# Kernel tuning notes

Measured on AMD Instinct MI355X. Metric: run time of the kernel, lower is better.

The kernel has to match this reference:

```python
import math
import jax
import jax.numpy as jnp
from jax import lax
import numpy as np

D_MODEL = 1024
BATCH = 4
SEQ = 4096
DEPTH = 4

GRID_W = 64
CTX_LEN = 256
F32 = jnp.float32
EPS = 1e-6
NEG = -1e30
N_MOD = 9
FFN_RESIDUAL = 0.5
D_FF = 256 * math.ceil(8 * D_MODEL / 3 / 256)
HEAD_DIM = 64
A_Q_HEADS = D_MODEL // (2 * HEAD_DIM)
A_KV_HEADS = max(1, A_Q_HEADS // 4)
WINDOW = 128
BLOCK = 128
ROPE_BASE = 10000.0
R_DIM = 64
R_HEADS = D_MODEL // (2 * R_DIM)
R_CHUNK = 128
R_MIN_EXP = 5.0
A_Q_W = A_Q_HEADS * HEAD_DIM
A_KV_W = A_KV_HEADS * HEAD_DIM
R_W = R_HEADS * R_DIM
Q_WIDTHS = (A_Q_W, R_W, R_W)
KV_WIDTHS = (A_KV_W, A_KV_W, R_W, R_W)
Q_SIDE = sum(Q_WIDTHS)
IN_W = Q_SIDE + sum(KV_WIDTHS)
MIX_W = A_Q_W + R_W
HY_EMB = 33
HY_ORDER = 64
HY_SHORT = 3
HY_MAX_DECAY = math.log(1e-2) / 0.3
HY_MIN_DECAY = math.log(1e-2) / 1.5
N_EVEN = (DEPTH + 1) // 2
N_ODD = DEPTH // 2


def rmsnorm(x, g):
    xf = x.astype(F32)
    y = xf * lax.rsqrt(jnp.mean(xf * xf, -1, keepdims=True) + EPS)
    return (y * g.astype(F32)).astype(x.dtype)


def adaln_in(x, g, m, i):
    return rmsnorm(x, g) * (1.0 + m[:, :, 3 * i + 1]) + m[:, :, 3 * i]


def adaln_out(x, y, g, m, i, w):
    return x + w * m[:, :, 3 * i + 2] * rmsnorm(y, g)


def swiglu(h, w_gate, w_up, w_down):
    return (jax.nn.silu(h @ w_gate) * (h @ w_up)) @ w_down


def macaron_half(s, m, i, g_pre, g_post, w_gate, w_up, w_down):
    h = adaln_in(s, g_pre, m, i)
    return adaln_out(s, swiglu(h, w_gate, w_up, w_down), g_post, m, i, FFN_RESIDUAL)


def split_cols(z, widths):
    idx = np.cumsum(widths)[:-1].tolist()
    return jnp.split(z, idx, axis=-1)


def heads(a, d):
    return a.reshape(a.shape[0], a.shape[1], -1, d)


def axial_rope(L):
    n_rows = L // GRID_W
    row = jnp.repeat(jnp.arange(n_rows, dtype=F32), GRID_W)
    col = jnp.tile(jnp.arange(GRID_W, dtype=F32), n_rows)
    nf = HEAD_DIM // 4
    inv = ROPE_BASE ** (-jnp.arange(nf, dtype=F32) / nf)
    ang = jnp.concatenate([row[:, None] * inv, col[:, None] * inv], -1)
    return jnp.cos(ang), jnp.sin(ang)


def line_rope(L, d):
    inv = ROPE_BASE ** (-jnp.linspace(0.0, 1.0, d // 2, dtype=F32))
    ang = jnp.arange(L, dtype=F32)[:, None] * inv
    return jnp.cos(ang), jnp.sin(ang)


def apply_rope(x, cos, sin):
    half = x.shape[-1] // 2
    x1, x2 = x[..., :half], x[..., half:]
    c, s = cos[None, :, None], sin[None, :, None]
    return jnp.concatenate([x1 * c - x2 * s, x1 * s + x2 * c], -1).astype(x.dtype)


def window_attention(q, k, v, kc, vc, sink):
    Bn, L, Hq, dh = q.shape
    G = k.shape[2]
    R = Hq // G
    nb = L // BLOCK
    T = BLOCK
    qb = q.reshape(Bn, nb, T, G, R, dh)
    pad = ((0, 0), (T, T), (0, 0), (0, 0))
    kp = jnp.pad(k, pad).reshape(Bn, nb + 2, T, G, dh)
    vp = jnp.pad(v, pad).reshape(Bn, nb + 2, T, G, dh)
    kb = jnp.concatenate([kp[:, :-2], kp[:, 1:-1], kp[:, 2:]], axis=2)
    vb = jnp.concatenate([vp[:, :-2], vp[:, 1:-1], vp[:, 2:]], axis=2)
    qi = jnp.arange(T)[:, None]
    kj = jnp.arange(3 * T)[None, :]
    kpos = jnp.arange(nb)[:, None, None] * T - T + kj
    valid = (jnp.abs(kj - T - qi) <= WINDOW)[None] & (kpos >= 0) & (kpos < L)
    scale = HEAD_DIM ** -0.5
    s_loc = jnp.einsum('bnqgrd,bnkgd->bngrqk', qb, kb).astype(F32) * scale
    s_loc = jnp.where(valid[None, :, None, None], s_loc, NEG)
    s_ctx = jnp.einsum('bnqgrd,bcgd->bngrqc', qb, kc).astype(F32) * scale
    s_sink = jnp.broadcast_to(sink.astype(F32).reshape(G, R)[None, None, :, :, None, None],
                              s_loc.shape[:-1] + (1,))
    p = jax.nn.softmax(jnp.concatenate([s_loc, s_ctx, s_sink], -1), axis=-1).astype(v.dtype)
    o = (jnp.einsum('bngrqk,bnkgd->bnqgrd', p[..., :3 * T], vb)
         + jnp.einsum('bngrqc,bcgd->bnqgrd', p[..., 3 * T:-1], vc))
    return o.reshape(Bn, L, Hq * dh)


def context_attention(qc, kc, vc, sink):
    Bn, C, Hq, dh = qc.shape
    G = kc.shape[2]
    R = Hq // G
    qg = qc.reshape(Bn, C, G, R, dh)
    s = jnp.einsum('bqgrd,bkgd->bgrqk', qg, kc).astype(F32) * HEAD_DIM ** -0.5
    s_sink = jnp.broadcast_to(sink.astype(F32).reshape(G, R)[None, :, :, None, None], s.shape[:-1] + (1,))
    p = jax.nn.softmax(jnp.concatenate([s, s_sink], -1), axis=-1)[..., :-1].astype(vc.dtype)
    return jnp.einsum('bgrqk,bkgd->bqgrd', p, vc).reshape(Bn, C, Hq * dh)


def retention_chunks(q, k, v, log_g, s0):
    Bn, L, H, _ = q.shape
    dv = v.shape[-1]
    n = L // R_CHUNK
    T = R_CHUNK
    idx = jnp.arange(T, dtype=F32)
    diff = idx[:, None] - idx[None, :]
    d_in = jnp.where(diff[None] >= 0, jnp.exp(jnp.maximum(diff, 0.0)[None] * log_g[:, None, None]), 0.0)
    d_q = jnp.exp((idx + 1.0)[None, :] * log_g[:, None])
    d_k = jnp.exp((T - 1.0 - idx)[None, :] * log_g[:, None])
    d_c = jnp.exp(T * log_g)

    def to_chunks(a):
        return a.astype(F32).reshape(Bn, n, T, H, -1).transpose(1, 0, 3, 2, 4)

    def step(S, inp):
        qi, ki, vi = inp
        att = jnp.einsum('bhtd,bhsd->bhts', qi, ki) * d_in
        o = (jnp.einsum('bhts,bhse->bhte', att, vi)
             + jnp.einsum('bhtd,bhde->bhte', qi, S) * d_q[None, :, :, None])
        S = S * d_c[None, :, None, None] + jnp.einsum('bhsd,bhse->bhde', ki * d_k[None, :, :, None], vi)
        return S, o

    S, o = lax.scan(step, s0, (to_chunks(q), to_chunks(k), to_chunks(v)))
    return o.transpose(1, 0, 3, 2, 4).reshape(Bn, L, H, dv), S


def retention_final_state(k, v, log_g):
    L = k.shape[1]
    w = jnp.exp((L - 1.0 - jnp.arange(L, dtype=F32))[:, None] * log_g[None, :])
    return jnp.einsum('bthd,bthe,th->bhde', k.astype(F32), v.astype(F32), w)


def retention_out(o, g):
    o = o * lax.rsqrt(jnp.mean(o * o, -1, keepdims=True) + EPS)
    return o.reshape(o.shape[0], o.shape[1], -1).astype(g.dtype) * jax.nn.silu(g)


def even_mixer(h, hc, w_in, sink, decay_logit, w_out, rope_a, rope_r, ctx_full):
    lg_f = jax.nn.log_sigmoid(decay_logit[0].astype(F32))
    lg_b = jax.nn.log_sigmoid(decay_logit[1].astype(F32))
    z = h @ w_in
    aq, rq, rg = split_cols(z[..., :Q_SIDE], Q_WIDTHS)
    ak, av, rk, rv = split_cols(z[..., Q_SIDE:], KV_WIDTHS)
    aq = apply_rope(heads(aq, HEAD_DIM), *rope_a)
    ak = apply_rope(heads(ak, HEAD_DIM), *rope_a)
    av = heads(av, HEAD_DIM)
    rq = apply_rope(heads(rq, R_DIM), *rope_r)
    rk = apply_rope(heads(rk, R_DIM), *rope_r) * R_DIM ** -0.5
    rv = heads(rv, R_DIM)
    if ctx_full:
        zc = hc @ w_in
        aqc, rqc, rgc = split_cols(zc[..., :Q_SIDE], Q_WIDTHS)
        akc, avc, rkc, rvc = split_cols(zc[..., Q_SIDE:], KV_WIDTHS)
    else:
        akc, avc, rkc, rvc = split_cols(hc @ w_in[:, Q_SIDE:], KV_WIDTHS)
    akc, avc = heads(akc, HEAD_DIM), heads(avc, HEAD_DIM)
    rkc, rvc = heads(rkc, R_DIM) * R_DIM ** -0.5, heads(rvc, R_DIM)
    if ctx_full:
        aqc, rqc = heads(aqc, HEAD_DIM), heads(rqc, R_DIM)
        zero = jnp.zeros((hc.shape[0], R_HEADS, R_DIM, R_DIM), F32)
        oc_f, s_f = retention_chunks(rqc, rkc, rvc, lg_f, zero)
        oc_b, s_b = retention_chunks(rqc[:, ::-1], rkc[:, ::-1], rvc[:, ::-1], lg_b, zero)
        yc = jnp.concatenate([context_attention(aqc, akc, avc, sink),
                              retention_out(oc_f + oc_b[:, ::-1], rgc)], -1) @ w_out
    else:
        s_f = retention_final_state(rkc, rvc, lg_f)
        s_b = retention_final_state(rkc[:, ::-1], rvc[:, ::-1], lg_b)
        yc = None
    o_f, _ = retention_chunks(rq, rk, rv, lg_f, s_f)
    o_b, _ = retention_chunks(rq[:, ::-1], rk[:, ::-1], rv[:, ::-1], lg_b, s_b)
    a = window_attention(aq, ak, av, akc, avc, sink)
    y = jnp.concatenate([a, retention_out(o_f + o_b[:, ::-1], rg)], -1) @ w_out
    return y, yc


def hyena_filter(L, f0, fb0, f1, fb1, f2, fb2, f3, freq):
    t = jnp.linspace(0.0, 1.0, L, dtype=F32)[:, None]
    bands = (HY_EMB - 1) // 2
    w = 2.0 * math.pi * jnp.arange(L, dtype=F32)[:, None] / L
    f = jnp.linspace(1e-4, bands - 1, bands, dtype=F32)[None]
    z = jnp.concatenate([t, jnp.cos(f * w), -jnp.sin(f * w)], -1)
    fr = freq.astype(F32)
    a = jnp.sin(fr * (z @ f0.astype(F32) + fb0.astype(F32)))
    a = jnp.sin(fr * (a @ f1.astype(F32) + fb1.astype(F32)))
    a = jnp.sin(fr * (a @ f2.astype(F32) + fb2.astype(F32)))
    k = (a @ f3.astype(F32)).reshape(L, 2, D_MODEL)
    deltas = jnp.abs(jnp.linspace(HY_MIN_DECAY, HY_MAX_DECAY, D_MODEL, dtype=F32))
    k = k * jnp.exp(-t * deltas)[:, None, :]
    return k[:, 0], k[:, 1]


def bidir_fftconv(u, k_f, k_b, bias):
    L = u.shape[1]
    k = jnp.concatenate([k_f, jnp.zeros_like(k_f[:1]), k_b[:0:-1]], 0)
    uf = jnp.fft.rfft(u.astype(F32), n=2 * L, axis=1)
    kf = jnp.fft.rfft(k, n=2 * L, axis=0)
    y = jnp.fft.irfft(uf * kf[None], n=2 * L, axis=1)[:, :L]
    return (y + u.astype(F32) * bias.astype(F32)).astype(u.dtype)


def short_conv(z, w, b):
    L = z.shape[1]
    half = HY_SHORT // 2
    zp = jnp.pad(z, ((0, 0), (half, half), (0, 0)))
    return sum(zp[:, i:i + L] * w[i] for i in range(HY_SHORT)) + b


def hyena_mixer(h, w_in, b_in, w_sh, b_sh, f0, fb0, f1, fb1, f2, fb2, f3, freq, bias, w_out):
    L = h.shape[1]
    z = short_conv(h @ w_in + b_in, w_sh, b_sh)
    x0, x1, v = jnp.split(z, 3, axis=-1)
    k_f, k_b = hyena_filter(L, f0, fb0, f1, fb1, f2, fb2, f3, freq)
    y = x0 * bidir_fftconv(v * x1, k_f, k_b, bias)
    return y @ w_out


def setup_inputs(seed: int = 0) -> dict:
    key = jax.random.key(seed)
    ks = iter(jax.random.split(key, 32))
    D = D_MODEL

    def nrm(shape, s):
        return jax.random.normal(next(ks), shape, F32) * s

    expo = jnp.arange(R_HEADS, dtype=F32) + R_MIN_EXP
    decay0 = jnp.log(2.0 ** expo - 1.0)
# ... rest of the reference not shown
```

## Files before the change

kernel.hip:

```cpp
#include <hip/hip_runtime.h>
#include <hip/hip_cooperative_groups.h>
#include <cstdio>
namespace cg = cooperative_groups;

#define LAS __attribute__((address_space(3)))
typedef unsigned short bf16_t;
typedef short bf16x8 __attribute__((ext_vector_type(8)));
typedef short bf16x4 __attribute__((ext_vector_type(4)));
typedef float f32x4 __attribute__((ext_vector_type(4)));
typedef unsigned u32x4 __attribute__((ext_vector_type(4)));

constexpr int D = 1024, NB = 4, SEQ = 4096, CL = 256, TL = NB * SEQ, TC = NB * CL, T = TL + TC, DFF = 2816, INW = 2816, HYW = 3072;
constexpr int NMOD = 9;
constexpr float EPS = 1e-6f;
constexpr int NCH = 34;
constexpr int LDS_BYTES = 144 * 1024;

constexpr size_t SZ_WGU = (size_t)2 * DFF * D * 2, SZ_WD = (size_t)D * DFF * 2, SZ_WIN = (size_t)INW * D * 2, SZ_WOUT = (size_t)D * D * 2, SZ_HWIN = (size_t)HYW * D * 2;
constexpr size_t WS_WGU = 0;
constexpr size_t WS_WD = WS_WGU + 8 * SZ_WGU;
constexpr size_t WS_WIN = WS_WD + 8 * SZ_WD;
constexpr size_t WS_WOUT = WS_WIN + 2 * SZ_WIN;
constexpr size_t WS_HWIN = WS_WOUT + 2 * SZ_WOUT;
constexpr size_t WS_HWOUT = WS_HWIN + 2 * SZ_HWIN;
constexpr size_t WS_MOD = WS_HWOUT + 2 * SZ_WOUT;
constexpr size_t WS_ROPE = WS_MOD + (size_t)4 * 5 * NMOD * D * 4;
constexpr size_t WS_XC = WS_ROPE + (size_t)4 * SEQ * 32 * 4;
constexpr size_t WS_H = WS_XC + (size_t)TC * D * 4;
constexpr size_t WS_BIG = WS_H + (size_t)T * D * 2;
constexpr size_t WS_Y = WS_BIG + (size_t)T * HYW * 2;
constexpr size_t WS_MIX = WS_Y + (size_t)T * D * 4;
constexpr size_t SZ_ST = (size_t)NB * NCH * 8 * 4096 * 4;
constexpr size_t WS_ST = WS_MIX + (size_t)T * D * 2;
constexpr size_t SZ_KF = (size_t)(SEQ + CL) * 2 * D * 4;
constexpr size_t WS_KF = WS_ST + 4 * SZ_ST;
constexpr size_t WS_YP = WS_KF + 2 * SZ_KF;
constexpr size_t WS_BAR = WS_YP + (size_t)4 * TC * D * 4;
constexpr size_t WS_CNT = WS_BAR + 16384;
constexpr size_t SZ_CNT = (size_t)12 * 2 * 64 * 256;
constexpr size_t WS_SLOT = WS_CNT + SZ_CNT;
constexpr size_t WS_END = WS_SLOT + (size_t)2 * TL * 4 * 4;

struct KP { const float* in[29]; float* out; unsigned char* ws; };
extern __shared__ __attribute__((aligned(16))) unsigned char g_smem[];
constexpr int PTAB_OFF = LDS_BYTES - 512;
__device__ __forceinline__ const float* pin_ld(int k) {
    const unsigned long long v = *(volatile LAS unsigned long long*)((LAS unsigned char*)g_smem + PTAB_OFF + 8 * k);
    const unsigned lo = __builtin_amdgcn_readfirstlane((unsigned)v), hi = __builtin_amdgcn_readfirstlane((unsigned)(v >> 32));
    return (const float*)(((unsigned long long)hi << 32) | lo);
}
struct KQ { float* out; unsigned char* ws; };
__device__ __forceinline__ KQ lq(KQ q) { asm volatile("" : "+s"(q.out), "+s"(q.ws)); return q; }

__device__ __forceinline__ bf16_t f2bf(float f) { unsigned u = __float_as_uint(f); u += 0x7FFFu + ((u >> 16) & 1u); return (bf16_t)(u >> 16); }
__device__ __forceinline__ float bf2f(bf16_t b) { return __uint_as_float(((unsigned)b) << 16); }
__device__ __forceinline__ float silu_f(float x) { return x * __builtin_amdgcn_rcpf(1.0f + __expf(-x)); }
__device__ __forceinline__ int ltid() { int t = threadIdx.x; asm volatile("" : "+v"(t)); return t; }
__device__ __forceinline__ float wave_sum(float v) {
#pragma unroll
    for (int o = 32; o > 0; o >>= 1) v += __shfl_xor(v, o, 64);
    return v;
}


#define XB_TMO      128
#define XB_XCNT(j)  (256  + 64 * (j))
#define XB_XSUB(j)  (1280 + 64 * (j))
#define XB_XGEN(j)  (2304 + 64 * (j))
#define XB_TOP      3328
#define XB_TOPGEN   3392
#define XCD_BAR_WORDS 3456
#define XB_SPIN_CAP (1u << 18)
__device__ __forceinline__ unsigned xb_ld(unsigned* p)              { return __hip_atomic_load(p, __ATOMIC_RELAXED, __HIP_MEMORY_SCOPE_AGENT); }
__device__ __forceinline__ unsigned xb_add(unsigned* p, unsigned v) { return __hip_atomic_fetch_add(p, v, __ATOMIC_RELAXED, __HIP_MEMORY_SCOPE_AGENT); }
__device__ __forceinline__ unsigned xb_xcc_id() { return (unsigned)__builtin_amdgcn_s_getreg((3 << 11) | 20) & 0xFu; }
#define XB_SPIN(cond, bar) do { unsigned _sp = 0; while (cond) { __builtin_amdgcn_s_sleep(1); \
    if ((++_sp & 255u) == 0u) { if (xb_ld(&(bar)[XB_TMO])) break; if (_sp > XB_SPIN_CAP) { atomicAdd(&(bar)[XB_TMO], 1u); break; } } } } while (0)
struct XcdBarrier { unsigned* bar; unsigned x; volatile LAS unsigned* st; };
__device__ __forceinline__ XcdBarrier xcd_barrier_post(unsigned* bar, volatile LAS unsigned* st) {
    XcdBarrier b; b.bar = bar; b.x = xb_xcc_id(); b.st = st;
    if (threadIdx.x == 0) (void)xb_add(&bar[XB_XCNT(b.x)], 1u);
    return b;
}
__device__ __forceinline__ void xcd_barrier_complete(unsigned* bar, unsigned x, unsigned& nloc, unsigned& nx) {
    const unsigned G = gridDim.x * gridDim.y * gridDim.z;
    unsigned sum, cnt, mine, sp = 0u;
    for (;;) {
        sum = 0u; cnt = 0u; mine = 0u;
#pragma unroll
        for (unsigned j = 0; j < 16; ++j) { const unsigned c = xb_ld(&bar[XB_XCNT(j)]); sum += c; cnt += (c > 0u) ? 1u : 0u; mine = (j == x) ? c : mine; }
        if (sum == G) break;
        __builtin_amdgcn_s_sleep(1);
        if ((++sp & 255u) == 0u) { if (xb_ld(&bar[XB_TMO])) break; if (sp > XB_SPIN_CAP) { atomicAdd(&bar[XB_TMO], 1u); break; } }
    }
    nloc = mine > 0u ? mine : 1u; nx = cnt > 0u ? cnt : 1u;
}
__device__ __forceinline__ void xcd_barrier_impl(unsigned* bar, volatile LAS unsigned* st) {
    asm volatile("s_waitcnt vmcnt(0)" ::: "memory");
    __syncthreads();
    if (ltid() == 0) {
        const unsigned x = xb_xcc_id();
        __builtin_amdgcn_s_waitcnt(0);
        unsigned nloc = st[0], nx = st[1];
        if (nloc == 0u) { xcd_barrier_complete(bar, x, nloc, nx); st[0] = nloc; st[1] = nx; }
        const unsigned old = xb_add(&bar[XB_XSUB(x)], 1u);
        const unsigned gen = old / nloc;
        if (old + 1u == (gen + 1u) * nloc) {
            __builtin_amdgcn_fence(__ATOMIC_RELEASE, "agent");
            asm volatile("s_waitcnt vmcnt(0)" ::: "memory");
            const unsigned og = xb_add(&bar[XB_TOP], 1u);
            const unsigned tg = og / nx;
            if (og + 1u == (tg + 1u) * nx) xb_add(&bar[XB_TOPGEN], 1u);
            else XB_SPIN(xb_ld(&bar[XB_TOPGEN]) == tg, bar);
            __builtin_amdgcn_fence(__ATOMIC_ACQUIRE, "agent");
            xb_add(&bar[XB_XGEN(x)], 1u);
            asm volatile("s_waitcnt vmcnt(0)" ::: "memory");
        } else {
            XB_SPIN(xb_ld(&bar[XB_XGEN(x)]) == gen, bar);
            __builtin_amdgcn_fence(__ATOMIC_ACQUIRE, "agent");
            asm volatile("s_waitcnt vmcnt(0)" ::: "memory");
        }
    }
    __syncthreads();
}
#define GRID_BAR() xcd_barrier_impl((unsigned*)(p.ws + WS_BAR), (volatile LAS unsigned*)((LAS unsigned char*)smem + LDS_BYTES - 16))

namespace pg8 {
constexpr int BM = 256, BK = 64, HALF = 128, HTB = HALF * BK * 2, STAGE_BYTES = 8 * HTB, NXCD = 8, WGM = 8;
__host__ __device__ __forceinline__ int lds_byte(int r, int c) { const int st = (r >> 4) * 2 + (c >> 5), rr = r & 15, cc = c & 31, ob = rr * 64 + cc * 2; return st * 1024 + (ob ^ (((ob >> 9) & 1) << 5)); }
__host__ __device__ __forceinline__ void stage_rc(int b, int& R, int& C) { const int st = b / 1024, sb = b % 1024, swz = sb ^ (((sb >> 9) & 1) << 5); R = (st >> 1) * 16 + swz / 64; C = (st & 1) * 32 + (swz % 64) / 2; }
__host__ __device__ __forceinline__ int perm32(int rho) { const int n = rho >> 4, i = rho & 15; return 8 * (i >> 2) + 4 * n + (i & 3); }
struct Unit { int pm, pn; };
struct Gemm { const bf16_t* A; const bf16_t* Bt; int M, N, K, ld; };
struct StaticOrder {
    int nM, nN, nwg, G, c;
    __device__ void init(int M, int N, int G_, int c_) { nM = M / BM; nN = N / BM; nwg = nM * nN; G = G_; c = c_; }
    __device__ bool next(int i, Unit& u) const {
        const long Lx = (long)i * G + c; if (Lx >= nwg) return false;
        int wgid = (int)Lx; { const int q = nwg / NXCD, r = nwg % NXCD, xcd = wgid % NXCD, off = wgid / NXCD; wgid = (xcd < r ? xcd * (q + 1) : r * (q + 1) + (xcd - r) * q) + off; }
        const int nig = WGM * nN, gid = wgid / nig, fm = gid * WGM, gsz = (nM - fm) < WGM ? (nM - fm) : WGM;
        u.pm = fm + ((wgid % nig) % gsz); u.pn = (wgid % nig) / gsz; return true;
    }
};
__device__ __forceinline__ unsigned cvt_pk_bf16(float lo, float hi) { unsigned r; asm volatile("v_cvt_pk_bf16_f32 %0, %1, %2" : "=v"(r) : "v"(lo), "v"(hi)); return r; }

struct EpiF32 {
    static constexpr bool PERM = false, AFTER_DRAIN = false;
    float* C; int ldc;
    __device__ __forceinline__ void operator()(const f32x4 (&acc)[2][2][4][2], const Unit& u, int wr, int wc, int fr, int fq) const {
        const int row0 = u.pm * BM + wr * 64 + fr, col0 = u.pn * BM + wc * 32 + 4 * fq;
#pragma unroll
        for (int ai = 0; ai < 2; ++ai)
#pragma unroll
            for (int m = 0; m < 4; ++m) { float* rowp = C + (size_t)(row0 + ai * HALF + m * 16) * ldc + col0;
#pragma unroll
                for (int bj = 0; bj < 2; ++bj)
#pragma unroll
                    for (int n = 0; n < 2; ++n) *(f32x4*)(rowp + bj * HALF + n * 16) = acc[ai][bj][m][n]; }
    }
};
struct EpiBf16 {
    static constexpr bool PERM = true, AFTER_DRAIN = false;
    bf16_t* O; int ldc; const float* bias;
    __device__ __forceinline__ void operator()(const f32x4 (&acc)[2][2][4][2], const Unit& u, int wr, int wc, int fr, int fq) const {
        const int row0 = u.pm * BM + wr * 64 + fr; const int col0 = u.pn * BM + wc * 32 + 8 * fq;
        f32x4 bv[2][2];
#pragma unroll
        for (int bj = 0; bj < 2; ++bj)
#pragma unroll
            for (int n = 0; n < 2; ++n) bv[bj][n] = bias ? *(const f32x4*)(bias + col0 + bj * HALF + 4 * n) : (f32x4){0.f, 0.f, 0.f, 0.f};
#pragma unroll
        for (int ai = 0; ai < 2; ++ai)
#pragma unroll
            for (int m = 0; m < 4; ++m) { bf16_t* rowp = O + (size_t)(row0 + ai * HALF + m * 16) * ldc + col0;
#pragma unroll
                for (int bj = 0; bj < 2; ++bj) { f32x4 v0 = acc[ai][bj][m][0] + bv[bj][0], v1 = acc[ai][bj][m][1] + bv[bj][1];
                    u32x4 w; w.x = cvt_pk_bf16(v0[0], v0[1]); w.y = cvt_pk_bf16(v0[2], v0[3]); w.z = cvt_pk_bf16(v1[0], v1[1]); w.w = cvt_pk_bf16(v1[2], v1[3]);
                    *(u32x4*)(rowp + bj * HALF) = w; } }
    }
};
struct EpiSwiGLU {
    static constexpr bool PERM = true, AFTER_DRAIN = false;
    bf16_t* O; int ldc;
    __device__ __forceinline__ void operator()(const f32x4 (&acc)[2][2][4][2], const Unit& u, int wr, int wc, int fr, int fq) const {
        const int row0 = u.pm * BM + wr * 64 + fr; const int col0 = u.pn * HALF + wc * 32 + 8 * fq;
#pragma unroll
        for (int ai = 0; ai < 2; ++ai)
#pragma unroll
            for (int m = 0; m < 4; ++m) { bf16_t* rowp = O + (size_t)(row0 + ai * HALF + m * 16) * ldc + col0;
                float v[8];
#pragma unroll
                for (int n = 0; n < 2; ++n)
#pragma unroll
                    for (int j = 0; j < 4; ++j) { const float g = acc[ai][0][m][n][j], up = acc[ai][1][m][n][j]; v[n * 4 + j] = silu_f(g) * up; }
                u32x4 w; w.x = cvt_pk_bf16(v[0], v[1]); w.y = cvt_pk_bf16(v[2], v[3]); w.z = cvt_pk_bf16(v[4], v[5]); w.w = cvt_pk_bf16(v[6], v[7]);
                *(u32x4*)rowp = w; }
    }
};


__device__ __forceinline__ void row_exchange(const f32x4 (&v)[2][2][4][2], const Unit& u, int wr, int wc, int fr, int fq, LAS unsigned char* lds, int wid, int lane, float* slots, unsigned* cnt) {
    LAS float* P = (LAS float*)lds;
    LAS float* S = (LAS float*)(lds + 4096);
#pragma unroll
// ... 657 lines not shown
            const int qpos = lat ? (cidx * 128 + i) : 0;
#define ATT_VALID(tl_) ((tl_) >= 3 || (lat && (cidx - 1 + (tl_)) >= 0 && (cidx - 1 + (tl_)) < 32))
#define ATT_KT0(tl_) ((tl_) >= 3 ? TL + b * CL + ((tl_) - 3) * 128 : b * SEQ + (cidx - 1 + (tl_)) * 128)
            int tl = 0; while (!ATT_VALID(tl)) ++tl;
            u32x4 kreg[2]; bf16x8 vreg[2];
            { const int kt0 = ATT_KT0(tl);
#pragma unroll
              for (int q = 0; q < 2; ++q) { const int idx = tid + 512 * q; const int r = idx >> 3, pc = idx & 7; const bf16_t* zr = Z + (size_t)(kt0 + r) * INW + gk * 64 + pc * 8;
                  kreg[q] = *(const u32x4*)(zr + 1536); vreg[q] = *(const bf16x8*)(zr + 1664); } }
            while (tl < 5) {
                const bool isc = tl >= 3; const int kp0 = isc ? 0 : (cidx - 1 + tl) * 128;
                __syncthreads();
#pragma unroll
                for (int q = 0; q < 2; ++q) { const int idx = tid + 512 * q; const int r = idx >> 3, pc = idx & 7;
                    *(u32x4*)(Kt + r * 72 + pc * 8) = kreg[q];
#pragma unroll
                    for (int j = 0; j < 8; ++j) Vt[(pc * 8 + j) * 136 + r] = (bf16_t)vreg[q][j]; }
                __syncthreads();
                int tn = tl + 1; while (tn < 5 && !ATT_VALID(tn)) ++tn;
                if (tn < 5) { const int kt0 = ATT_KT0(tn);
#pragma unroll
                    for (int q = 0; q < 2; ++q) { const int idx = tid + 512 * q; const int r = idx >> 3, pc = idx & 7; const bf16_t* zr = Z + (size_t)(kt0 + r) * INW + gk * 64 + pc * 8;
                        kreg[q] = *(const u32x4*)(zr + 1536); vreg[q] = *(const bf16x8*)(zr + 1664); } }
                f32x4 st[8];
                float mloc = -1e30f;
#pragma unroll
                for (int mt = 0; mt < 8; ++mt) {
                    f32x4 a = (f32x4){0.f, 0.f, 0.f, 0.f};
#pragma unroll
                    for (int k2 = 0; k2 < 2; ++k2) { const bf16x8 kf = *(const bf16x8*)(Kt + (16 * mt + ln) * 72 + 32 * k2 + 8 * g4); a = __builtin_amdgcn_mfma_f32_16x16x32_bf16(kf, qf[k2], a, 0, 0, 0); }
                    if (!isc) {
#pragma unroll
                        for (int rg = 0; rg < 4; ++rg) { const int dd = qpos - (kp0 + 16 * mt + 4 * g4 + rg); if (dd > 128 || dd < -128) a[rg] = -1e30f; }
                    }
#pragma unroll
                    for (int rg = 0; rg < 4; ++rg) mloc = fmaxf(mloc, a[rg]);
                    st[mt] = a;
                    __builtin_amdgcn_sched_barrier(0);
                }
                mloc = fmaxf(mloc, __shfl_xor(mloc, 16, 64)); mloc = fmaxf(mloc, __shfl_xor(mloc, 32, 64));
                const float mnew = fmaxf(mx, mloc);
                const float sc = __expf(mx - mnew); mx = mnew; l *= sc;
#pragma unroll
                for (int m = 0; m < 4; ++m) O[m] *= sc;
#pragma unroll
                for (int mt = 0; mt < 8; ++mt)
#pragma unroll
                    for (int rg = 0; rg < 4; ++rg) { const float pv = __expf(st[mt][rg] - mnew); st[mt][rg] = pv; l += pv; }
#pragma unroll
                for (int ks = 0; ks < 4; ++ks) {
                    const bf16x8 pfr = pack8(st[2 * ks], st[2 * ks + 1]);
#pragma unroll
                    for (int m = 0; m < 4; ++m) {
                        const bf16_t* vr = Vt + (16 * m + ln) * 136 + 32 * ks + 4 * g4;
                        const bf16x4 v0 = *(const bf16x4*)vr, v1 = *(const bf16x4*)(vr + 16);
                        const bf16x8 vf = __builtin_shufflevector(v0, v1, 0, 1, 2, 3, 4, 5, 6, 7);
                        O[m] = __builtin_amdgcn_mfma_f32_16x16x32_bf16(vf, pfr, O[m], 0, 0, 0);
                    }
                    __builtin_amdgcn_sched_barrier(0);
                }
                tl = tn;
            }
#undef ATT_VALID
#undef ATT_KT0
            l += __shfl_xor(l, 16, 64); l += __shfl_xor(l, 32, 64);
            const float inv = 1.0f / l;
#pragma unroll
            for (int m = 0; m < 4; ++m) {
                uint2 o2; o2.x = pg8::cvt_pk_bf16(O[m][0] * inv, O[m][1] * inv); o2.y = pg8::cvt_pk_bf16(O[m][2] * inv, O[m][3] * inv);
                *(uint2*)(MIX + (size_t)(t0 + i) * D + h * 64 + 16 * m + 4 * g4) = o2;
            }
        }
    }
    __syncthreads();
}

__device__ __forceinline__ void h2_shortconv(const KQ p_in, int o, int M, unsigned char* smem) {
    const KQ p = lq(p_in);
    const int tid = ltid();
    const bf16_t* ZH = (const bf16_t*)(p.ws + WS_BIG);
    const float* w = pin_ld(17) + (size_t)o * 3 * HYW; const float* bs = pin_ld(18) + (size_t)o * HYW;
    bf16_t* VXT = (bf16_t*)(p.ws + WS_Y); bf16_t* X0T = VXT + (size_t)D * TL;
    bf16_t* tx = (bf16_t*)smem;
    bf16_t* tv = tx + 64 * 72;
    const int tok = tid >> 3, cg8 = (tid & 7) * 8;
    float* wl = (float*)(smem + 32768);
    { const int c0b = (blockIdx.x & 15) * 64;
      for (int i = tid; i < 768; i += 512) { const int k = i >> 8, q = (i >> 6) & 3, c = i & 63; const int col = k * 1024 + c0b + c; wl[i] = (q < 3) ? w[q * HYW + col] : bs[col]; } }
    __syncthreads();
    for (int it = blockIdx.x; it < (TL / 64) * 16; it += gridDim.x) {
        const int c0 = (it & 15) * 64, t0 = (it >> 4) * 64;
        const int t = t0 + tok; const int pos = t & (SEQ - 1); const bool first = pos == 0, last = pos == SEQ - 1;
        float zz[3][8];
#pragma unroll
        for (int k = 0; k < 3; ++k) {
            const int c = k * 1024 + c0 + cg8;
            const bf16x8 zc = *(const bf16x8*)(ZH + (size_t)t * HYW + c);
            bf16x8 zp = zc, zn = zc;
            if (!first) zp = *(const bf16x8*)(ZH + (size_t)(t - 1) * HYW + c);
            if (!last) zn = *(const bf16x8*)(ZH + (size_t)(t + 1) * HYW + c);
            const float* wk = wl + k * 256 + cg8;
#pragma unroll
            for (int j = 0; j < 8; ++j) {
                float sacc = wk[192 + j] + bf2f((bf16_t)zc[j]) * wk[64 + j];
                if (!first) sacc += bf2f((bf16_t)zp[j]) * wk[j];
                if (!last) sacc += bf2f((bf16_t)zn[j]) * wk[128 + j];
                zz[k][j] = sacc;
            }
        }
        __syncthreads();
#pragma unroll
        for (int j = 0; j < 8; ++j) { tx[(cg8 + j) * 72 + tok] = f2bf(zz[0][j]); tv[(cg8 + j) * 72 + tok] = f2bf(zz[2][j] * zz[1][j]); }
        __syncthreads();
        { const int ch = tid >> 3, tk = (tid & 7) * 8;
          *(u32x4*)(X0T + (size_t)(c0 + ch) * TL + t0 + tk) = *(const u32x4*)(tx + ch * 72 + tk);
          *(u32x4*)(VXT + (size_t)(c0 + ch) * TL + t0 + tk) = *(const u32x4*)(tv + ch * 72 + tk); }
    }
    __syncthreads();
    if (M > TL) {
        float* VX = (float*)(p.ws + WS_Y); bf16_t* X0 = (bf16_t*)(p.ws + WS_H);
        for (int idx = TL * D + blockIdx.x * 512 + tid; idx < M * D; idx += gridDim.x * 512) {
            const int t = idx >> 10, d = idx & 1023;
            const int pos = (t - TL) & (CL - 1); const bool first = pos == 0, last = pos == CL - 1;
            float zz[3];
#pragma unroll
            for (int k = 0; k < 3; ++k) {
                const int c = k * 1024 + d;
                float sacc = bs[c] + bf2f(ZH[(size_t)t * HYW + c]) * w[HYW + c];
                if (!first) sacc += bf2f(ZH[(size_t)(t - 1) * HYW + c]) * w[c];
                if (!last) sacc += bf2f(ZH[(size_t)(t + 1) * HYW + c]) * w[2 * HYW + c];
                zz[k] = sacc;
            }
            VX[idx] = zz[2] * zz[1]; X0[idx] = f2bf(zz[0]);
        }
    }
}

typedef float f32x16 __attribute__((ext_vector_type(16)));
__device__ __forceinline__ void h3_longconv(const KQ p_in, int o, bool ctx_full, unsigned char* smem) {
    const KQ p = lq(p_in);
    const int tid = ltid(), w = tid >> 6, lane = tid & 63;
    const float* bias = pin_ld(27) + (size_t)o * D;
    {
        const bf16_t* VXT = (const bf16_t*)(p.ws + WS_Y); const bf16_t* X0T = VXT + (size_t)D * TL;
        bf16_t* HMT = (bf16_t*)(p.ws + WS_H);
        const bf16_t* RKT = (const bf16_t*)(p.ws + WS_KF + (size_t)o * SZ_KF);
        constexpr int RK2_OFF = 16384 + 64, U_OFF = 2 * 16384 + 128, CH_BYTES = U_OFF + 142 * 256;
        const int cw = w >> 2, w4 = w & 3;
        const int ct = tid & 255;
        unsigned char* cb = smem + cw * CH_BYTES;
        unsigned char* ub = cb + U_OFF;
        const int r = lane & 31, hh = lane >> 5;
        for (int pr = blockIdx.x; pr < D / 2; pr += gridDim.x) {
            const int d = pr * 2 + cw;
            __syncthreads();
            { const bf16_t* src = RKT + (size_t)d * 8192;
              for (int i = ct; i < 1024; i += 256) *(u32x4*)(cb + i * 16) = *(const u32x4*)(src + i * 8);
              for (int i = ct; i < 2 * 7 * 4 * 4; i += 256) { const int side = i / 112, rem = i % 112; unsigned z0 = 0u; asm volatile("" : "+v"(z0)); *(u32x4*)(ub + (side ? (135 * 4 * 64) : 0) + rem * 16) = (u32x4){z0, z0, z0, z0}; }
#pragma unroll 4
              for (int i = ct; i < 4 * 512; i += 256) { const int b = i >> 9, pc = i & 511;
                  const u32x4 v = *(const u32x4*)(VXT + (size_t)d * TL + b * SEQ + pc * 8);
                  const int col = ((pc >> 2) + 7) * 4 + b, q = pc & 3;
                  *(u32x4*)(ub + col * 64 + ((q ^ ((col >> 2) & 3)) * 16)) = v; } }
            __syncthreads();
            { const bf16_t* rk = (const bf16_t*)cb; bf16_t* rk2 = (bf16_t*)(cb + RK2_OFF);
#pragma unroll 4
              for (int i = ct; i < 4096; i += 256) { const unsigned lo = rk[2 * i + 1]; const unsigned hi = (2 * i + 2 < 8192) ? rk[2 * i + 2] : 0u; *(unsigned*)(rk2 + 2 * i) = lo | (hi << 16); } }
            __syncthreads();
            f32x16 acc[4];
#pragma unroll
            for (int j = 0; j < 4; ++j)
#pragma unroll
                for (int q = 0; q < 16; ++q) acc[j][q] = 0.f;
            const bf16_t* rsel = (const bf16_t*)(cb + ((r & 1) ? 0 : RK2_OFF));
            const int adj = (r & 1) ? 0 : -1;
            const int bq = r & 3;
#define H3_LOAD(AF, BF, U) do { \
                _Pragma("unroll") for (int s2 = 0; s2 < 2; ++s2) { \
                    const unsigned* ap = (const unsigned*)(Ab + 64 * (3 - (U)) + 32 * s2); \
                    u32x4 t4; t4.x = ap[0]; t4.y = ap[1]; t4.z = ap[2]; t4.w = ap[3]; \
                    AF[s2] = __builtin_bit_cast(bf16x8, t4); } \
                _Pragma("unroll") for (int j = 0; j < 4; ++j) { \
                    int c_ = Lb - 256 * (U) + 2048 * j; c_ = c_ < LO ? LO : (c_ > HI ? HI : c_); \
                    BF[j][0] = *(const bf16x8*)(ub + c_ + off[U][0]); BF[j][1] = *(const bf16x8*)(ub + c_ + off[U][1]); } } while (0)
#define H3_MMA(AF, BF) do { \
                _Pragma("unroll") for (int s2 = 0; s2 < 2; ++s2) \
                _Pragma("unroll") for (int j = 0; j < 4; ++j) acc[j] = __builtin_amdgcn_mfma_f32_32x32x16_bf16(AF[s2], BF[j][s2], acc[j], 0, 0, 0); } while (0)
            {
                const int dlo = 32 * w4 - 127;
                const int LO = (24 + bq) * 64, HI = (540 + bq) * 64;
                int off[4][2];
#pragma unroll
                for (int u = 0; u < 4; ++u) { const int sw = ((r >> 2) + 2 - u) & 3; off[u][0] = (hh ^ sw) * 16; off[u][1] = ((2 + hh) ^ sw) * 16; }
                int Lb = (((r >> 2) + 134) * 4 + bq) * 64;
                const unsigned char* Ab = (const unsigned char*)(rsel + (4095 - 32 * dlo - r + 8 * hh + adj)) - 192;
                bf16x8 afA[2], bfA[4][2], afB[2], bfB[4][2];
                H3_LOAD(afA, bfA, 0);
                for (int g = 0; g < 39; ++g) {
                    H3_LOAD(afB, bfB, 1);
// ... 13 lines not shown
                    __builtin_amdgcn_sched_barrier(0);
                    H3_MMA(afB, bfB);
                    __builtin_amdgcn_sched_barrier(0);
                }
                H3_LOAD(afB, bfB, 1);
                __builtin_amdgcn_sched_barrier(0);
                H3_MMA(afA, bfA);
                __builtin_amdgcn_sched_barrier(0);
                H3_LOAD(afA, bfA, 2);
                __builtin_amdgcn_sched_barrier(0);
                H3_MMA(afB, bfB);
                H3_MMA(afA, bfA);
            }
#undef H3_LOAD
#undef H3_MMA
            __syncthreads();
            const float bd = bias[d];
#pragma unroll
            for (int j = 0; j < 4; ++j) {
                const int n1 = 8 * (4 * w4 + j) + (r >> 2);
                const int col = (n1 + 7) * 4 + bq; const int sw = (col >> 2) & 3;
                bf16_t* up = (bf16_t*)(ub + col * 64);
#pragma unroll
                for (int q4 = 0; q4 < 4; ++q4) {
                    bf16_t* pp = up + ((q4 ^ sw) * 8) + 4 * hh;
                    const bf16x4 uv = *(const bf16x4*)pp;
                    uint2 o2; o2.x = pg8::cvt_pk_bf16(acc[j][4 * q4] + bd * bf2f((bf16_t)uv[0]), acc[j][4 * q4 + 1] + bd * bf2f((bf16_t)uv[1]));
                    o2.y = pg8::cvt_pk_bf16(acc[j][4 * q4 + 2] + bd * bf2f((bf16_t)uv[2]), acc[j][4 * q4 + 3] + bd * bf2f((bf16_t)uv[3]));
                    *(uint2*)pp = o2;
                }
            }
            __syncthreads();
#pragma unroll 2
            for (int i = ct; i < 4 * 512; i += 256) { const int b = i >> 9, pc = i & 511;
                const int col = ((pc >> 2) + 7) * 4 + b, q = pc & 3;
                const bf16x8 yv = *(const bf16x8*)(ub + col * 64 + ((q ^ ((col >> 2) & 3)) * 16));
                const size_t gi = (size_t)d * TL + b * SEQ + pc * 8;
                const bf16x8 xv = *(const bf16x8*)(X0T + gi);
                u32x4 o4;
                o4.x = pg8::cvt_pk_bf16(bf2f((bf16_t)yv[0]) * bf2f((bf16_t)xv[0]), bf2f((bf16_t)yv[1]) * bf2f((bf16_t)xv[1]));
                o4.y = pg8::cvt_pk_bf16(bf2f((bf16_t)yv[2]) * bf2f((bf16_t)xv[2]), bf2f((bf16_t)yv[3]) * bf2f((bf16_t)xv[3]));
                o4.z = pg8::cvt_pk_bf16(bf2f((bf16_t)yv[4]) * bf2f((bf16_t)xv[4]), bf2f((bf16_t)yv[5]) * bf2f((bf16_t)xv[5]));
                o4.w = pg8::cvt_pk_bf16(bf2f((bf16_t)yv[6]) * bf2f((bf16_t)xv[6]), bf2f((bf16_t)yv[7]) * bf2f((bf16_t)xv[7]));
                *(u32x4*)(HMT + gi) = o4; }
        }
        __syncthreads();
    }
    if (ctx_full) {
        const float* VX = (const float*)(p.ws + WS_Y); const bf16_t* X0 = (const bf16_t*)(p.ws + WS_H);
        bf16_t* MIX = (bf16_t*)(p.ws + WS_MIX);
        const float* kf = (const float*)(p.ws + WS_KF + (size_t)o * SZ_KF) + (size_t)2 * SEQ * D;
        for (int idx = blockIdx.x * 512 + tid; idx < (TC / 8) * D; idx += gridDim.x * 512) {
            const int d = idx & 1023, og = idx >> 10;
            const int bb = og >> 5, n0 = (og & 31) * 8, tb = TL + bb * CL;
            const float* up = VX + (size_t)tb * D + d;
            float acc[8];
#pragma unroll
            for (int j = 0; j < 8; ++j) acc[j] = 0.f;
#pragma unroll 1
            for (int mb = 0; mb < CL; mb += 8) {
                float kk[15], uu[8];
#pragma unroll
                for (int q = 0; q < 15; ++q) { const int lag = n0 - mb - 7 + q;
                    kk[q] = (lag >= 0) ? ((lag < CL) ? kf[(size_t)lag * D + d] : 0.f) : ((-lag < CL) ? kf[(size_t)(CL - lag) * D + d] : 0.f); }
#pragma unroll
                for (int u = 0; u < 8; ++u) uu[u] = up[(size_t)(mb + u) * D];
#pragma unroll
                for (int u = 0; u < 8; ++u)
#pragma unroll
                    for (int j = 0; j < 8; ++j) acc[j] += uu[u] * kk[7 - u + j];
            }
            const float bd = bias[d];
#pragma unroll
            for (int j = 0; j < 8; ++j) { const size_t ti = (size_t)(tb + n0 + j) * D + d; MIX[ti] = f2bf(bf2f(X0[ti]) * (acc[j] + bd * VX[ti])); }
        }
    }
}

__device__ __forceinline__ void h3b_transpose(const KQ p_in, unsigned char* smem) {
    const KQ p = lq(p_in);
    const int tid = ltid();
    const bf16_t* HMT = (const bf16_t*)(p.ws + WS_H); bf16_t* MIX = (bf16_t*)(p.ws + WS_MIX);
    bf16_t* tile = (bf16_t*)smem;
    for (int it = blockIdx.x; it < (TL / 64) * 16; it += gridDim.x) {
        const int c0 = (it & 15) * 64, t0 = (it >> 4) * 64;
        __syncthreads();
        { const int ch = tid >> 3, tk = (tid & 7) * 8; *(u32x4*)(tile + ch * 72 + tk) = *(const u32x4*)(HMT + (size_t)(c0 + ch) * TL + t0 + tk); }
        __syncthreads();
        { const int tok = tid >> 3, cg8 = (tid & 7) * 8; unsigned short v[8];
#pragma unroll
          for (int j = 0; j < 8; ++j) v[j] = tile[(cg8 + j) * 72 + tok];
          u32x4 o4; o4.x = v[0] | ((unsigned)v[1] << 16); o4.y = v[2] | ((unsigned)v[3] << 16); o4.z = v[4] | ((unsigned)v[5] << 16); o4.w = v[6] | ((unsigned)v[7] << 16);
          *(u32x4*)(MIX + (size_t)(t0 + tok) * D + c0 + cg8) = o4; }
    }
    __syncthreads();
}

__global__ void __launch_bounds__(512, 2) mega_fwd(KP kp) {
    unsigned char* const smem = g_smem;
    if (threadIdx.x < 29) *(LAS unsigned long long*)((LAS unsigned char*)g_smem + PTAB_OFF + 8 * threadIdx.x) = ((const unsigned long long*)__builtin_amdgcn_kernarg_segment_ptr())[threadIdx.x];
    KQ p; p.out = kp.out; p.ws = kp.ws;
    cg::grid_group grid = cg::this_grid();
    if (threadIdx.x < 4) ((volatile LAS unsigned*)(LAS unsigned char*)smem)[(LDS_BYTES - 16) / 4 + threadIdx.x] = 0u;
    __syncthreads();
    if (threadIdx.x == 0) (void)xb_add(&((unsigned*)(lq(p).ws + WS_BAR))[XB_XCNT(xb_xcc_id())], 1u);
    grid.sync();
    float* smf = (float*)smem;
#define Hb ((bf16_t*)(lq(p).ws + WS_H))
#define BIG ((bf16_t*)(lq(p).ws + WS_BIG))
#define Y ((bf16_t*)(lq(p).ws + WS_Y))
#define MIX ((bf16_t*)(lq(p).ws + WS_MIX))

#ifndef NO_P0
    p0_setup(p, smf);
#endif
    GRID_BAR();
    rowphase(p, 0, nullptr, 0, 0, 0.f, nullptr, T, 0, pin_ld(6), 0, 1, Hb, true, 0);
    GRID_BAR();
    for (int l = 0; l < 4; ++l) {
        const bool ctx_live = l <= 2, ctx_full = l < 2;
        const int Mff = ctx_live ? T : TL, Mpost = ctx_full ? T : TL;
        for (int sub = 0; sub < 3; ++sub) {
            const bf16_t* Ao; const bf16_t* Bo; int Ko; int Mo;
            if (sub != 1) {
                const int fi = sub >> 1; const int M = (sub == 0) ? Mff : Mpost;
                { pg8::EpiSwiGLU E{BIG, DFF}; run_gemm(smem, Hb, (const bf16_t*)(lq(p).ws + WS_WGU + (size_t)(l * 2 + fi) * SZ_WGU), M, 2 * DFF, D, E); }
                GRID_BAR();
                Ao = BIG; Bo = (const bf16_t*)(lq(p).ws + WS_WD + (size_t)(l * 2 + fi) * SZ_WD); Ko = DFF; Mo = M;
            } else {
                if ((l & 1) == 0) {
                    const int e = l >> 1;
                    { pg8::EpiBf16 E{BIG, INW, nullptr}; run_gemm(smem, Hb, (const bf16_t*)(lq(p).ws + WS_WIN + (size_t)e * SZ_WIN), Mff, INW, D, E); }
                    GRID_BAR();
#ifndef NO_M1
                    m1_rope_states(p, e, smf);
#endif
                    GRID_BAR();
#ifndef NO_M2
                    m2_scan(p, e);
#endif
                    GRID_BAR();
#ifndef NO_M3
                    m3_outputs(p, e, ctx_full, smem);
#endif
                    GRID_BAR();
                    Bo = (const bf16_t*)(lq(p).ws + WS_WOUT + (size_t)e * SZ_WOUT);
                } else {
                    const int o = l >> 1;
                    { pg8::EpiBf16 E{BIG, HYW, pin_ld(16) + (size_t)o * HYW}; run_gemm(smem, Hb, (const bf16_t*)(lq(p).ws + WS_HWIN + (size_t)o * SZ_HWIN), Mpost, HYW, D, E); }
                    GRID_BAR();
#ifndef NO_H2
                    h2_shortconv(p, o, Mpost, smem);
#endif
                    GRID_BAR();
#ifndef NO_H3
                    h3_longconv(p, o, ctx_full, smem);
#endif
                    GRID_BAR();
                    h3b_transpose(p, smem);
                    GRID_BAR();
                    Bo = (const bf16_t*)(lq(p).ws + WS_HWOUT + (size_t)o * SZ_WOUT);
                }
                Ao = MIX; Ko = D; Mo = Mpost;
            }
            const int gidx = 2 + 3 * sub;
            const int ln = (sub == 2) ? l + 1 : l; const bool has_next = ln < 4; const int lnn = has_next ? ln : l;
            const int pre_i = (sub == 2) ? 0 : sub + 1;
            const int Mn = has_next ? ((sub == 2) ? ((ln <= 2) ? T : TL) : ((sub == 0) ? Mff : Mpost)) : 0;
            const float* gpost = pin_ld(7) + (size_t)(l * 3 + sub) * D; const float* gpre = pin_ld(6) + (size_t)(lnn * 3 + pre_i) * D;
            const float wg = (sub == 1) ? 1.0f : 0.5f;
            {
                pg8::EpiFusedRow EF;
                EF.xin = (l == 0 && sub == 0) ? pin_ld(0) : (const float*)lq(p).out; EF.xout = lq(p).out; EF.H = has_next ? Hb : nullptr;
                EF.gate = modp(lq(p), l, 0, gidx); EF.gpost = gpost; EF.wgt = wg;
                EF.gpre = gpre; EF.shift = modp(lq(p), lnn, 0, 3 * pre_i); EF.scale = modp(lq(p), lnn, 0, 3 * pre_i + 1);
                EF.slots = (float*)(lq(p).ws + WS_SLOT); EF.cnt = (unsigned*)(lq(p).ws + WS_CNT) + (size_t)(l * 3 + sub) * 2 * 64 * 64;
                run_gemm_f32_split(smem, Ao, Bo, Mo, Ko, EF, (float*)(lq(p).ws + WS_YP));
            }
            GRID_BAR();
            if (Mo > TL) {
                rowphase(p, Mo, Y, l, gidx, wg, gpost, Mn, lnn, gpre, 3 * pre_i, 3 * pre_i + 1, has_next ? Hb : nullptr, l == 0 && sub == 0, TL);
                GRID_BAR();
            }
        }
    }
}

extern "C" void kernel_launch(void* const* d_in, const int* in_sizes, int n_in, void* d_out, int out_size, void* d_ws, size_t ws_size, hipStream_t stream) {
    static int grid = 0;
    if (grid == 0) {
        if (n_in != 29 || out_size != TL * D || ws_size < WS_END) { fprintf(stderr, "kernel_launch: unexpected shapes: n_in %d out %d ws %zu (need %zu)\n", n_in, out_size, ws_size, (size_t)WS_END); grid = -1; return; }
        int dev = 0, cus = 0, per_cu = 0;
        (void)hipGetDevice(&dev);
        (void)hipDeviceGetAttribute(&cus, hipDeviceAttributeMultiprocessorCount, dev);
        if (hipFuncSetAttribute((const void*)mega_fwd, hipFuncAttributeMaxDynamicSharedMemorySize, LDS_BYTES) != hipSuccess) { fprintf(stderr, "kernel_launch: hipFuncSetAttribute failed\n"); grid = -1; return; }
        if (hipOccupancyMaxActiveBlocksPerMultiprocessor(&per_cu, (const void*)mega_fwd, 512, LDS_BYTES) != hipSuccess || per_cu < 1) { fprintf(stderr, "kernel_launch: occupancy query says %d\n", per_cu); per_cu = 1; }
        (void)hipGetLastError();
        grid = cus >= 256 ? 256 : cus;
    }
    if (grid < 0) return;
    (void)hipMemsetAsync((unsigned char*)d_ws + WS_BAR, 0, 16384 + SZ_CNT, stream);
    KP kp{};
    for (int i = 0; i < 29; ++i) kp.in[i] = (const float*)d_in[i];
    kp.out = (float*)d_out; kp.ws = (unsigned char*)d_ws;
    void* args[] = {&kp};
    hipError_t e = hipLaunchCooperativeKernel((const void*)mega_fwd, dim3(grid), dim3(512), args, LDS_BYTES, stream);
    if (e != hipSuccess) fprintf(stderr, "cooperative launch failed: %s (grid %d)\n", hipGetErrorString(e), grid);
}
```

Baseline: 4.797 ms.

## Replace post-GEMM grid barrier with 64-block sub-barrier and widen transpose tiles

The context-row epilogue (rowphase) now runs on 64 blocks that meet at a counter-based sub-barrier, instead of every block paying a second full grid barrier after each GEMM. The Hyena short-conv and the mix transpose now handle 128 and 256 tokens per tile, with branchless neighbour loads and more loads in flight per iteration. This is meant to cut barrier and latency overhead, at the cost of more LDS use per tile. It assumes the GEMM writes that rowphase needs come only from those 64 blocks, or are otherwise already visible to them.

After: 4.719 ms. No clear change (-1.6%).

```diff
diff --git a/kernel.hip b/kernel.hip
--- a/kernel.hip
+++ b/kernel.hip
@@ -37,7 +37,7 @@
 constexpr size_t WS_YP = WS_KF + 2 * SZ_KF;
 constexpr size_t WS_BAR = WS_YP + (size_t)4 * TC * D * 4;
 constexpr size_t WS_CNT = WS_BAR + 16384;
-constexpr size_t SZ_CNT = (size_t)12 * 2 * 64 * 256;
+constexpr size_t SZ_CNT = (size_t)12 * 2 * 64 * 256 + 12 * 256;
 constexpr size_t WS_SLOT = WS_CNT + SZ_CNT;
 constexpr size_t WS_END = WS_SLOT + (size_t)2 * TL * 4 * 4;
 
@@ -120,6 +120,19 @@
             __builtin_amdgcn_fence(__ATOMIC_ACQUIRE, "agent");
             asm volatile("s_waitcnt vmcnt(0)" ::: "memory");
         }
+    }
+    __syncthreads();
+}
+__device__ __forceinline__ void sub_barrier(unsigned* word, unsigned n) {
+    asm volatile("s_waitcnt vmcnt(0)" ::: "memory");
+    __syncthreads();
+    if (ltid() == 0) {
+        __builtin_amdgcn_fence(__ATOMIC_RELEASE, "agent");
+        asm volatile("s_waitcnt vmcnt(0)" ::: "memory");
+        (void)xb_add(word, 1u);
+        for (unsigned sp = 0; sp < (1u << 21); ++sp) { if (xb_ld(word) >= n) break; __builtin_amdgcn_s_sleep(2); }
+        __builtin_amdgcn_fence(__ATOMIC_ACQUIRE, "agent");
+        asm volatile("s_waitcnt vmcnt(0)" ::: "memory");
     }
     __syncthreads();
 }
@@ -943,39 +956,47 @@
     const float* w = pin_ld(17) + (size_t)o * 3 * HYW; const float* bs = pin_ld(18) + (size_t)o * HYW;
     bf16_t* VXT = (bf16_t*)(p.ws + WS_Y); bf16_t* X0T = VXT + (size_t)D * TL;
     bf16_t* tx = (bf16_t*)smem;
-    bf16_t* tv = tx + 64 * 72;
+    bf16_t* tv = tx + 64 * 136;
     const int tok = tid >> 3, cg8 = (tid & 7) * 8;
-    float* wl = (float*)(smem + 32768);
+    float* wl = (float*)(smem + 40960);
     { const int c0b = (blockIdx.x & 15) * 64;
       for (int i = tid; i < 768; i += 512) { const int k = i >> 8, q = (i >> 6) & 3, c = i & 63; const int col = k * 1024 + c0b + c; wl[i] = (q < 3) ? w[q * HYW + col] : bs[col]; } }
     __syncthreads();
-    for (int it = blockIdx.x; it < (TL / 64) * 16; it += gridDim.x) {
-        const int c0 = (it & 15) * 64, t0 = (it >> 4) * 64;
-        const int t = t0 + tok; const int pos = t & (SEQ - 1); const bool first = pos == 0, last = pos == SEQ - 1;
-        float zz[3][8];
-#pragma unroll
-        for (int k = 0; k < 3; ++k) {
-            const int c = k * 1024 + c0 + cg8;
-            const bf16x8 zc = *(const bf16x8*)(ZH + (size_t)t * HYW + c);
-            bf16x8 zp = zc, zn = zc;
-            if (!first) zp = *(const bf16x8*)(ZH + (size_t)(t - 1) * HYW + c);
-            if (!last) zn = *(const bf16x8*)(ZH + (size_t)(t + 1) * HYW + c);
-            const float* wk = wl + k * 256 + cg8;
-#pragma unroll
-            for (int j = 0; j < 8; ++j) {
-                float sacc = wk[192 + j] + bf2f((bf16_t)zc[j]) * wk[64 + j];
-                if (!first) sacc += bf2f((bf16_t)zp[j]) * wk[j];
-                if (!last) sacc += bf2f((bf16_t)zn[j]) * wk[128 + j];
-                zz[k][j] = sacc;
+    for (int it = blockIdx.x; it < (TL / 128) * 16; it += gridDim.x) {
+        const int c0 = (it & 15) * 64, t0 = (it >> 4) * 128;
+        bf16x8 zc[2][3], zp[2][3], zn[2][3];
+#pragma unroll
+        for (int g = 0; g < 2; ++g) {
+            const int t = t0 + tok + 64 * g; const int pos = t & (SEQ - 1); const bool first = pos == 0, last = pos == SEQ - 1;
+#pragma unroll
+            for (int k = 0; k < 3; ++k) {
+                const int c = k * 1024 + c0 + cg8;
+                zc[g][k] = *(const bf16x8*)(ZH + (size_t)t * HYW + c);
+                zp[g][k] = *(const bf16x8*)(ZH + (size_t)(first ? t : t - 1) * HYW + c);
+                zn[g][k] = *(const bf16x8*)(ZH + (size_t)(last ? t : t + 1) * HYW + c);
             }
         }
         __syncthreads();
 #pragma unroll
-        for (int j = 0; j < 8; ++j) { tx[(cg8 + j) * 72 + tok] = f2bf(zz[0][j]); tv[(cg8 + j) * 72 + tok] = f2bf(zz[2][j] * zz[1][j]); }
+        for (int g = 0; g < 2; ++g) {
+            const int t = t0 + tok + 64 * g; const int pos = t & (SEQ - 1); const float mf = (pos == 0) ? 0.f : 1.f, ml = (pos == SEQ - 1) ? 0.f : 1.f;
+            float zz[3][8];
+#pragma unroll
+            for (int k = 0; k < 3; ++k) {
+                const float* wk = wl + k * 256 + cg8;
+#pragma unroll
+                for (int j = 0; j < 8; ++j)
+                    zz[k][j] = wk[192 + j] + bf2f((bf16_t)zc[g][k][j]) * wk[64 + j] + mf * bf2f((bf16_t)zp[g][k][j]) * wk[j] + ml * bf2f((bf16_t)zn[g][k][j]) * wk[128 + j];
+            }
+#pragma unroll
+            for (int j = 0; j < 8; ++j) { tx[(cg8 + j) * 136 + tok + 64 * g] = f2bf(zz[0][j]); tv[(cg8 + j) * 136 + tok + 64 * g] = f2bf(zz[2][j] * zz[1][j]); }
+        }
         __syncthreads();
         { const int ch = tid >> 3, tk = (tid & 7) * 8;
-          *(u32x4*)(X0T + (size_t)(c0 + ch) * TL + t0 + tk) = *(const u32x4*)(tx + ch * 72 + tk);
-          *(u32x4*)(VXT + (size_t)(c0 + ch) * TL + t0 + tk) = *(const u32x4*)(tv + ch * 72 + tk); }
+#pragma unroll
+          for (int q = 0; q < 2; ++q) {
+            *(u32x4*)(X0T + (size_t)(c0 + ch) * TL + t0 + tk + 64 * q) = *(const u32x4*)(tx + ch * 136 + tk + 64 * q);
+            *(u32x4*)(VXT + (size_t)(c0 + ch) * TL + t0 + tk + 64 * q) = *(const u32x4*)(tv + ch * 136 + tk + 64 * q); } }
     }
     __syncthreads();
     if (M > TL) {
@@ -1155,16 +1176,23 @@
     const int tid = ltid();
     const bf16_t* HMT = (const bf16_t*)(p.ws + WS_H); bf16_t* MIX = (bf16_t*)(p.ws + WS_MIX);
     bf16_t* tile = (bf16_t*)smem;
-    for (int it = blockIdx.x; it < (TL / 64) * 16; it += gridDim.x) {
-        const int c0 = (it & 15) * 64, t0 = (it >> 4) * 64;
+    for (int it = blockIdx.x; it < (TL / 256) * 16; it += gridDim.x) {
+        const int c0 = (it & 15) * 64, t0 = (it >> 4) * 256;
+        u32x4 ld[4];
+        { const int ch = tid >> 3, tk = (tid & 7) * 8;
+#pragma unroll
+          for (int q = 0; q < 4; ++q) ld[q] = *(const u32x4*)(HMT + (size_t)(c0 + ch) * TL + t0 + tk + 64 * q);
+          __syncthreads();
+#pragma unroll
+          for (int q = 0; q < 4; ++q) *(u32x4*)(tile + ch * 264 + tk + 64 * q) = ld[q]; }
         __syncthreads();
-        { const int ch = tid >> 3, tk = (tid & 7) * 8; *(u32x4*)(tile + ch * 72 + tk) = *(const u32x4*)(HMT + (size_t)(c0 + ch) * TL + t0 + tk); }
-        __syncthreads();
-        { const int tok = tid >> 3, cg8 = (tid & 7) * 8; unsigned short v[8];
-#pragma unroll
-          for (int j = 0; j < 8; ++j) v[j] = tile[(cg8 + j) * 72 + tok];
-          u32x4 o4; o4.x = v[0] | ((unsigned)v[1] << 16); o4.y = v[2] | ((unsigned)v[3] << 16); o4.z = v[4] | ((unsigned)v[5] << 16); o4.w = v[6] | ((unsigned)v[7] << 16);
-          *(u32x4*)(MIX + (size_t)(t0 + tok) * D + c0 + cg8) = o4; }
+        { const int cg8 = (tid & 7) * 8;
+#pragma unroll
+          for (int q = 0; q < 4; ++q) { const int tok = (tid >> 3) + 64 * q; unsigned short v[8];
+#pragma unroll
+              for (int j = 0; j < 8; ++j) v[j] = tile[(cg8 + j) * 264 + tok];
+              u32x4 o4; o4.x = v[0] | ((unsigned)v[1] << 16); o4.y = v[2] | ((unsigned)v[3] << 16); o4.z = v[4] | ((unsigned)v[5] << 16); o4.w = v[6] | ((unsigned)v[7] << 16);
+              *(u32x4*)(MIX + (size_t)(t0 + tok) * D + c0 + cg8) = o4; } }
     }
     __syncthreads();
 }
@@ -1250,11 +1278,11 @@
                 EF.slots = (float*)(lq(p).ws + WS_SLOT); EF.cnt = (unsigned*)(lq(p).ws + WS_CNT) + (size_t)(l * 3 + sub) * 2 * 64 * 64;
                 run_gemm_f32_split(smem, Ao, Bo, Mo, Ko, EF, (float*)(lq(p).ws + WS_YP));
             }
+            if (Mo > TL && blockIdx.x < 64) {
+                sub_barrier((unsigned*)(lq(p).ws + WS_CNT) + (size_t)12 * 2 * 64 * 64 + (l * 3 + sub) * 64, 64u);
+                rowphase(p, Mo, Y, l, gidx, wg, gpost, Mn, lnn, gpre, 3 * pre_i, 3 * pre_i + 1, has_next ? Hb : nullptr, l == 0 && sub == 0, TL);
+            }
             GRID_BAR();
-            if (Mo > TL) {
-                rowphase(p, Mo, Y, l, gidx, wg, gpost, Mn, lnn, gpre, 3 * pre_i, 3 * pre_i + 1, has_next ? Hb : nullptr, l == 0 && sub == 0, TL);
-                GRID_BAR();
-            }
         }
     }
 }
```
